# Kernel tuning notes

Measured on AMD Instinct MI355X. Metric: run time of the kernel, lower is better.

Reference implementation:

```python
"""Hybrid autoregressive decoder trunk: DEPTH post-norm (DeepNorm) layers.

Each layer: x <- LN(ALPHA*x + MixBlock(x)); x <- LN(ALPHA*x + SwiGLU(x)).
MixBlock: one combined input projection whose columns are partitioned among
  (A) S5 diagonal complex SSM (32 groups x 16 channels, 64 complex states/group) + weight GLU
  (B) Griffin recurrent branch: gelu gate * RG-LRU(causal depthwise conv4(x)), 8 heads
  (C) forgetting attention (FoX): 8 heads x 64, cumulative log-forget-gate logit bias,
      causal, swept in 128-query blocks
  plus 3 x D_MODEL per-channel merge-gate logits and 8 forget-gate logits.
Each branch is projected to D_MODEL, gated by sigmoid(gate_b), summed, then one
output projection.

Inputs: x (BATCH, SEQ, D_MODEL) float32; all parameters stacked on a leading DEPTH axis.
Output: (BATCH, SEQ, D_MODEL).
"""
import math
import jax, jax.numpy as jnp
from jax import lax
import numpy as np

D_MODEL = 1024
BATCH = 4
SEQ = 4096
DEPTH = 4

BRANCH_WIDTH = D_MODEL // 2
N_BRANCH = 3
S5_WIDTH = BRANCH_WIDTH
S5_GROUP = 16
S5_GROUPS = S5_WIDTH // S5_GROUP
S5_STATE = 64
S5_DT_MIN = 0.001
S5_DT_MAX = 0.1
LRU_WIDTH = BRANCH_WIDTH
LRU_HEADS = 8
LRU_HEAD_DIM = LRU_WIDTH // LRU_HEADS
LRU_C = 8.0
LRU_A_MIN = 0.9
LRU_A_MAX = 0.999
CONV_WIDTH = 4
FOX_HEAD_DIM = 64
FOX_HEADS = BRANCH_WIDTH // FOX_HEAD_DIM
FOX_WIDTH = FOX_HEADS * FOX_HEAD_DIM
FOX_FORGET_BIAS = 3.0
Q_BLOCK = 128
FFN_HIDDEN = ((8 * D_MODEL + 3 * 256 - 1) // (3 * 256)) * 256
ALPHA = (2.0 * DEPTH) ** 0.25
BETA = (8.0 * DEPTH) ** -0.25
LN_EPS = 1e-5
IN_SIZES = (S5_WIDTH, LRU_WIDTH, LRU_WIDTH, FOX_WIDTH, FOX_WIDTH, FOX_WIDTH, FOX_HEADS, N_BRANCH * D_MODEL)
IN_TOTAL = sum(IN_SIZES)


def _layer_norm(x, g, b):
    x32 = x.astype(jnp.float32)
    mu = jnp.mean(x32, axis=-1, keepdims=True)
    var = jnp.mean(jnp.square(x32 - mu), axis=-1, keepdims=True)
    y = (x32 - mu) * lax.rsqrt(var + LN_EPS) * g.astype(jnp.float32) + b.astype(jnp.float32)
    return y.astype(x.dtype)


def _linear_scan(a, b):
    """h_t = a_t * h_{t-1} + b_t along axis 1, h_{-1} = 0 (real or complex)."""
    def combine(left, right):
        a_l, b_l = left
        a_r, b_r = right
        return a_r * a_l, a_r * b_l + b_r
    _, h = lax.associative_scan(combine, (a, b), axis=1)
    return h


def _s5_branch(u, a_re, a_im, log_dt, b_re, b_im, c_re, c_im, d_skip, w_glu, b_glu):
    bsz, L, _ = u.shape
    f32 = jnp.float32
    ug = u.astype(f32).reshape(bsz, L, S5_GROUPS, S5_GROUP)
    lam = lax.complex(a_re.astype(f32), a_im.astype(f32))
    dt = jnp.exp(log_dt.astype(f32))[:, None]
    lam_bar = jnp.exp(lam * dt)
    b_c = lax.complex(b_re.astype(f32), b_im.astype(f32))
    b_bar = ((lam_bar - 1.0) / lam)[:, :, None] * b_c
    bu = jnp.einsum('blgc,gpc->blgp', ug.astype(jnp.complex64), b_bar)
    h = _linear_scan(jnp.broadcast_to(lam_bar, bu.shape), bu)
    c_c = lax.complex(c_re.astype(f32), c_im.astype(f32))
    y = jnp.einsum('blgp,gcp->blgc', h, c_c).real + d_skip.astype(f32).reshape(S5_GROUPS, S5_GROUP) * ug
    y = jax.nn.gelu(y.reshape(bsz, L, S5_WIDTH))
    y = y * jax.nn.sigmoid(y @ w_glu.astype(f32) + b_glu.astype(f32))
    return y.astype(u.dtype)


def _rglru_branch(xb, gate, conv_w, conv_b, w_a, b_a, w_x, b_x, lam):
    bsz, L, _ = xb.shape
    f32 = jnp.float32
    xp = jnp.pad(xb, ((0, 0), (CONV_WIDTH - 1, 0), (0, 0)))
    xc = conv_b + sum(conv_w[k] * xp[:, k:k + L] for k in range(CONV_WIDTH))
    xh = xc.reshape(bsz, L, LRU_HEADS, LRU_HEAD_DIM)
    r = jax.nn.sigmoid(jnp.einsum('blhi,hij->blhj', xh, w_a) + b_a).astype(f32)
    i = jax.nn.sigmoid(jnp.einsum('blhi,hij->blhj', xh, w_x) + b_x).astype(f32)
    log_a = -LRU_C * jax.nn.softplus(-lam.astype(f32).reshape(LRU_HEADS, LRU_HEAD_DIM)) * r
    a = jnp.exp(log_a)
    mult = jnp.sqrt(-jnp.expm1(2.0 * log_a))
    h = _linear_scan(a, mult * (i * xh.astype(f32)))
    y = jax.nn.gelu(gate.astype(f32)) * h.reshape(bsz, L, LRU_WIDTH)
    return y.astype(xb.dtype)


def _fox_branch(q, k, v, fg_logit, b_f):
    bsz, L, _ = q.shape
    f32 = jnp.float32
    q = q.reshape(bsz, L, FOX_HEADS, FOX_HEAD_DIM)
    k = k.reshape(bsz, L, FOX_HEADS, FOX_HEAD_DIM)
    v = v.reshape(bsz, L, FOX_HEADS, FOX_HEAD_DIM)
    log_f = jax.nn.log_sigmoid((fg_logit + b_f).astype(f32))
    cum = jnp.cumsum(log_f, axis=1).transpose(0, 2, 1)
    kpos = jnp.arange(L)
    scale = FOX_HEAD_DIM ** -0.5

    def one_block(blk):
        start = blk * Q_BLOCK
        qb = lax.dynamic_slice_in_dim(q, start, Q_BLOCK, axis=1)
        cq = lax.dynamic_slice_in_dim(cum, start, Q_BLOCK, axis=2)
        s = jnp.einsum('bqhd,bkhd->bhqk', qb, k).astype(f32) * scale
        s = s + cq[..., None] - cum[:, :, None, :]
        qpos = start + jnp.arange(Q_BLOCK)
        s = jnp.where(kpos[None, :] <= qpos[:, None], s, -jnp.inf)
        p = jax.nn.softmax(s, axis=-1)
        return jnp.einsum('bhqk,bkhd->bqhd', p.astype(v.dtype), v)

    out = lax.map(one_block, jnp.arange(L // Q_BLOCK))
    return out.transpose(1, 0, 2, 3, 4).reshape(bsz, L, FOX_WIDTH)


def setup_inputs(seed: int = 0) -> dict:
    key = jax.random.key(seed)
    ks = iter(jax.random.split(key, 40))
    f32 = jnp.float32

    def nrm(shape, scale):
        return scale * jax.random.normal(next(ks), shape, f32)

    n = jnp.arange(S5_STATE, dtype=f32)
    x = nrm((BATCH, SEQ, D_MODEL), 1.0)
    w_in = nrm((DEPTH, D_MODEL, IN_TOTAL), D_MODEL ** -0.5)
    b_f = FOX_FORGET_BIAS + nrm((DEPTH, FOX_HEADS), 0.1)
    b_gate = nrm((DEPTH, N_BRANCH * D_MODEL), 0.01)
    s5_a_re = -0.5 + nrm((DEPTH, S5_GROUPS, S5_STATE), 0.01)
    s5_a_im = math.pi * n + nrm((DEPTH, S5_GROUPS, S5_STATE), 0.01)
    s5_log_dt = jax.random.uniform(next(ks), (DEPTH, S5_GROUPS), f32, math.log(S5_DT_MIN), math.log(S5_DT_MAX))
    s5_b_re = nrm((DEPTH, S5_GROUPS, S5_STATE, S5_GROUP), (2 * S5_GROUP) ** -0.5)
    s5_b_im = nrm((DEPTH, S5_GROUPS, S5_STATE, S5_GROUP), (2 * S5_GROUP) ** -0.5)
    s5_c_re = nrm((DEPTH, S5_GROUPS, S5_GROUP, S5_STATE), (2 * S5_STATE) ** -0.5)
    s5_c_im = nrm((DEPTH, S5_GROUPS, S5_GROUP, S5_STATE), (2 * S5_STATE) ** -0.5)
    s5_d = nrm((DEPTH, S5_WIDTH), 1.0)
    s5_w_glu = nrm((DEPTH, S5_WIDTH, S5_WIDTH), S5_WIDTH ** -0.5)
    s5_b_glu = nrm((DEPTH, S5_WIDTH), 0.01)
    lru_conv_w = nrm((DEPTH, CONV_WIDTH, LRU_WIDTH), CONV_WIDTH ** -0.5)
    lru_conv_b = nrm((DEPTH, LRU_WIDTH), 0.01)
    lru_w_a = nrm((DEPTH, LRU_HEADS, LRU_HEAD_DIM, LRU_HEAD_DIM), LRU_HEAD_DIM ** -0.5)
    lru_b_a = nrm((DEPTH, LRU_HEADS, LRU_HEAD_DIM), 0.01)
    lru_w_x = nrm((DEPTH, LRU_HEADS, LRU_HEAD_DIM, LRU_HEAD_DIM), LRU_HEAD_DIM ** -0.5)
    lru_b_x = nrm((DEPTH, LRU_HEADS, LRU_HEAD_DIM), 0.01)
    a_c = jax.random.uniform(next(ks), (DEPTH, LRU_WIDTH), f32, LRU_A_MIN, LRU_A_MAX)
    sig = a_c ** (1.0 / LRU_C)
    lru_lambda = jnp.log(sig) - jnp.log1p(-sig)
    w_branch = nrm((DEPTH, N_BRANCH, BRANCH_WIDTH, D_MODEL), BRANCH_WIDTH ** -0.5)
    w_out = nrm((DEPTH, D_MODEL, D_MODEL), BETA * D_MODEL ** -0.5)
    ln1_g = 1.0 + nrm((DEPTH, D_MODEL), 0.01)
    ln1_b = nrm((DEPTH, D_MODEL), 0.01)
    w_ffn_gate = nrm((DEPTH, D_MODEL, FFN_HIDDEN), D_MODEL ** -0.5)
    w_ffn_up = nrm((DEPTH, D_MODEL, FFN_HIDDEN), D_MODEL ** -0.5)
    w_ffn_down = nrm((DEPTH, FFN_HIDDEN, D_MODEL), BETA * FFN_HIDDEN ** -0.5)
    ln2_g = 1.0 + nrm((DEPTH, D_MODEL), 0.01)
    ln2_b = nrm((DEPTH, D_MODEL), 0.01)
    return {"x": x, "w_in": w_in, "b_f": b_f, "b_gate": b_gate,
            "s5_a_re": s5_a_re, "s5_a_im": s5_a_im, "s5_log_dt": s5_log_dt,
            "s5_b_re": s5_b_re, "s5_b_im": s5_b_im, "s5_c_re": s5_c_re, "s5_c_im": s5_c_im,
            "s5_d": s5_d, "s5_w_glu": s5_w_glu, "s5_b_glu": s5_b_glu,
            "lru_conv_w": lru_conv_w, "lru_conv_b": lru_conv_b,
            "lru_w_a": lru_w_a, "lru_b_a": lru_b_a, "lru_w_x": lru_w_x, "lru_b_x": lru_b_x,
            "lru_lambda": lru_lambda, "w_branch": w_branch, "w_out": w_out,
            "ln1_g": ln1_g, "ln1_b": ln1_b,
            "w_ffn_gate": w_ffn_gate, "w_ffn_up": w_ffn_up, "w_ffn_down": w_ffn_down,
            "ln2_g": ln2_g, "ln2_b": ln2_b}


def reference(x, w_in, b_f, b_gate, s5_a_re, s5_a_im, s5_log_dt, s5_b_re, s5_b_im, s5_c_re, s5_c_im,
              s5_d, s5_w_glu, s5_b_glu, lru_conv_w, lru_conv_b, lru_w_a, lru_b_a, lru_w_x, lru_b_x,
              lru_lambda, w_branch, w_out, ln1_g, ln1_b, w_ffn_gate, w_ffn_up, w_ffn_down, ln2_g, ln2_b):
    split_at = np.cumsum(IN_SIZES)[:-1].tolist()
    bsz, L, _ = x.shape
    for l in range(DEPTH):
        z = x @ w_in[l]
        u_s5, x_lru, g_lru, q, k, v, fg, gate_logits = jnp.split(z, split_at, axis=-1)
        y_s5 = _s5_branch(u_s5, s5_a_re[l], s5_a_im[l], s5_log_dt[l], s5_b_re[l], s5_b_im[l],
                          s5_c_re[l], s5_c_im[l], s5_d[l], s5_w_glu[l], s5_b_glu[l])
        y_lru = _rglru_branch(x_lru, g_lru, lru_conv_w[l], lru_conv_b[l], lru_w_a[l], lru_b_a[l],
                              lru_w_x[l], lru_b_x[l], lru_lambda[l])
        y_fox = _fox_branch(q, k, v, fg, b_f[l])
        ys = jnp.stack([y_s5, y_lru, y_fox], axis=2)
        proj = jnp.einsum('blkc,kcd->blkd', ys, w_branch[l])
        gates = jax.nn.sigmoid(gate_logits + b_gate[l]).reshape(bsz, L, N_BRANCH, D_MODEL)
        mixed = jnp.sum(gates * proj, axis=2) @ w_out[l]
        x = _layer_norm(ALPHA * x + mixed, ln1_g[l], ln1_b[l])
        hid = jax.nn.silu(x @ w_ffn_gate[l]) * (x @ w_ffn_up[l])
        x = _layer_norm(ALPHA * x + hid @ w_ffn_down[l], ln2_g[l], ln2_b[l])
    return x
```

## Files before the change

### kernel.hip

```cpp
#include <hip/hip_runtime.h>
#include <hip/hip_cooperative_groups.h>
#include <cstdio>
#include <cstdint>
namespace cg = cooperative_groups;
namespace pg8 {
#define PG8_LAS __attribute__((address_space(3)))
typedef unsigned short bf16_t;
typedef short bf16x8 __attribute__((ext_vector_type(8)));
typedef float f32x4 __attribute__((ext_vector_type(4)));
typedef unsigned u32x4 __attribute__((ext_vector_type(4)));
constexpr int BM = 256, BK = 64, HALF = 128, HTB = HALF * BK * 2  , STAGE_BYTES = 8 * HTB, NXCD = 8, WGM = 8;

__host__ __device__ __forceinline__ int lds_byte(int r, int c) { const int st = (r >> 4) * 2 + (c >> 5), rr = r & 15, cc = c & 31, ob = rr * 64 + cc * 2; return st * 1024 + (ob ^ (((ob >> 9) & 1) << 5)); }
__host__ __device__ __forceinline__ void stage_rc(int b, int& R, int& C) { const int st = b / 1024, sb = b % 1024, swz = sb ^ (((sb >> 9) & 1) << 5); R = (st >> 1) * 16 + swz / 64; C = (st & 1) * 32 + (swz % 64) / 2; }
__host__ __device__ __forceinline__ int perm32(int rho) { const int n = rho >> 4, i = rho & 15; return 8 * (i >> 2) + 4 * n + (i & 3); }

struct Unit { int pm, pn; };
struct Gemm { const bf16_t* A; const bf16_t* Bt; int M, N, K; };

struct StaticOrder {
    int nM, nN, nwg, G, c;
    __host__ __device__ void init(int M, int N, int G_, int c_) { nM = M / BM; nN = N / BM; nwg = nM * nN; G = G_; c = c_; }
    __host__ __device__ bool next(int i, Unit& u) const {
        const long L = (long)i * G + c; if (L >= nwg) return false;
// ... 326 lines not shown
    unsigned char* ws = WSP(a);
    LAS float* scr = (LAS float*)(lds + wave * 16384);
    constexpr int I0 = 16 * 96, I1 = I0 + 16 * 96, I2 = I1 + 3 * 8 * 32, I3 = I2 + 16 * 32, I4 = I3 + 16 * 88, I5 = I4 + 16 * 88, I6 = I5 + 44 * 32, I7 = I6 + 8 * 16;
    for (int it = gw; it < I7; it += NGW) {
        if (it < I0) tr_item(INP(a, I_WIN) + (size_t)l * D * NINF, NINF, D, 0, 96, (bf16*)(ws + WS_WIN), 0, 0, scr, it, lane);
        else if (it < I1) tr_item(INP(a, I_WIN) + (size_t)l * D * NINF, NINF, D, 3080, 96, (bf16*)(ws + WS_WIN), 0, 3072, scr, it - I0, lane);
        else if (it < I2) { const int r = it - I1, k = r / 256; tr_item(INP(a, I_WBR) + (size_t)(l * 3 + k) * BW * D, D, BW, 0, 32, (bf16*)(ws + WS_WBR), 0, k * 1024, scr, r - k * 256, lane); }
        else if (it < I3) tr_item(INP(a, I_WOUT) + (size_t)l * D * D, D, D, 0, 32, (bf16*)(ws + WS_WOUT), 0, 0, scr, it - I2, lane);
        else if (it < I4) tr_item(INP(a, I_WFG) + (size_t)l * D * FF, FF, D, 0, 88, (bf16*)(ws + WS_WGU), 1, 0, scr, it - I3, lane);
        else if (it < I5) tr_item(INP(a, I_WFU) + (size_t)l * D * FF, FF, D, 0, 88, (bf16*)(ws + WS_WGU), 2, 0, scr, it - I4, lane);
        else if (it < I6) tr_item(INP(a, I_WFD) + (size_t)l * FF * D, D, FF, 0, 32, (bf16*)(ws + WS_WD), 0, 0, scr, it - I5, lane);
        else tr_item(INP(a, I_WGLU) + (size_t)l * BW * BW, BW, BW, 0, 16, (bf16*)(ws + WS_WGLU), 0, 0, scr, it - I6, lane);
    }
    { float* wfg = (float*)(ws + WS_WFG); const float* win = INP(a, I_WIN) + (size_t)l * D * NINF;
      for (int e = gw * 64 + lane; e < 8 * D; e += NGW * 64) { const int h = e >> 10, k = e & 1023; wfg[e] = win[(size_t)k * NINF + 3072 + h]; } }
    { bf16* wax = (bf16*)(ws + WS_WAX);
      for (int e = gw * 64 + lane; e < 8 * 2 * 64 * 64; e += NGW * 64) { const int h = e >> 13, gt = (e >> 12) & 1, j = (e >> 6) & 63, i = e & 63;
          const float* src = (gt ? INP(a, I_WX) : INP(a, I_WA)) + ((size_t)(l * 8 + h) * 64 + i) * 64 + j; wax[e] = (bf16)f2bf(*src); } }
    {
        bf16* KERN = (bf16*)(ws + WS_KERN); bf16* WB = (bf16*)(ws + WS_WB); bf16* WDD = (bf16*)(ws + WS_WDD); float* LAMC = (float*)(ws + WS_LAMC);
        LAS float* Tre = scr; LAS float* Tim = scr + 1024;
        for (int it = gw; it < 32 * 65; it += NGW) {
            const int g = it / 65, j = it - g * 65, p = lane;
            const float are = INP(a, I_ARE)[(l * 32 + g) * 64 + p], aim = INP(a, I_AIM)[(l * 32 + g) * 64 + p], dt = expf(INP(a, I_LOGDT)[l * 32 + g]);
            float lbr, lbi, er, ei;
            cexp_pow(are, aim, dt, 1, lbr, lbi);
            cexp_pow(are, aim, dt, j, er, ei);
            const float nr = lbr - 1.f, ni = lbi, den = 1.f / (are * are + aim * aim);
            const float cfr = (nr * are + ni * aim) * den, cfi = (ni * are - nr * aim) * den;
            if (j == 64) { LAMC[(g * 64 + p) * 2] = er; LAMC[(g * 64 + p) * 2 + 1] = ei; }
            const float* cre = INP(a, I_CRE) + (size_t)(l * 32 + g) * 16 * 64; const float* cim = INP(a, I_CIM) + (size_t)(l * 32 + g) * 16 * 64;
            if (j >= 1) {
                const int t = j - 1;
#pragma unroll 4
                for (int c = 0; c < 16; ++c) { const float cr = cre[c * 64 + p], ci = cim[c * 64 + p];
                    bf16* d = WDD + ((size_t)g * 1024 + t * 16 + c) * 128 + p;
                    d[0] = (bf16)f2bf(cr * er - ci * ei); d[64] = (bf16)f2bf(-(cr * ei + ci * er)); }
            }
            if (j <= 63) {
                const f32x4* brp = (const f32x4*)(INP(a, I_BRE) + ((size_t)(l * 32 + g) * 64 + p) * 16); const f32x4* bip = (const f32x4*)(INP(a, I_BIM) + ((size_t)(l * 32 + g) * 64 + p) * 16);
                const int s = 63 - j;
                bf16* wbr = WB + ((size_t)g * 128 + p) * 1024 + s * 16; bf16* wbi = WB + ((size_t)g * 128 + 64 + p) * 1024 + s * 16;
#pragma unroll
                for (int q = 0; q < 4; ++q) { const f32x4 br = brp[q], bi = bip[q]; f32x4 tr, ti;
#pragma unroll
                    for (int e = 0; e < 4; ++e) { const float bbr = cfr * br[e] - cfi * bi[e], bbi = cfr * bi[e] + cfi * br[e]; tr[e] = er * bbr - ei * bbi; ti[e] = er * bbi + ei * bbr; }
                    *(LAS f32x4*)(Tre + p * 16 + 4 * q) = tr; *(LAS f32x4*)(Tim + p * 16 + 4 * q) = ti;
                    v2u w; w.x = pk2(tr[0], tr[1]); w.y = pk2(tr[2], tr[3]); *(v2u*)(wbr + 4 * q) = w;
                    w.x = pk2(ti[0], ti[1]); w.y = pk2(ti[2], ti[3]); *(v2u*)(wbi + 4 * q) = w; }
                LDS_WAIT();
                const int c = lane >> 2, cq = lane & 3; f32x4 acc = {0.f, 0.f, 0.f, 0.f};
#pragma unroll 4
                for (int p4 = 0; p4 < 16; ++p4) { const f32x4 cr = *(const f32x4*)(cre + c * 64 + 4 * p4), ci = *(const f32x4*)(cim + c * 64 + 4 * p4);
#pragma unroll
                    for (int e = 0; e < 4; ++e) { const f32x4 tr = *(const LAS f32x4*)(Tre + (4 * p4 + e) * 16 + 4 * cq), ti = *(const LAS f32x4*)(Tim + (4 * p4 + e) * 16 + 4 * cq); acc = acc + tr * cr[e] - ti * ci[e]; } }
                v2u w; w.x = pk2(acc[0], acc[1]); w.y = pk2(acc[2], acc[3]);
                *(v2u*)(KERN + (((size_t)g * 64 + j) * 16 + c) * 16 + 4 * cq) = w;
                LDS_WAIT();
            }
        }
    }
}

__device__ __forceinline__ void ln_phase(const float* src, float* X, bf16* XN, const float* gam, const float* bet, int gw, int NGW, int lane) {
    asm volatile("" : "+v"(lane)); asm volatile("" : "+s"(gw));
    for (int m = gw; m < M; m += NGW) {
        const f32x4* xr = (const f32x4*)(src + (size_t)m * D) + lane;
        f32x4 v[4];
#pragma unroll
        for (int j = 0; j < 4; ++j) v[j] = xr[64 * j];
        if (gam) {
            float s = 0.f;
#pragma unroll
            for (int j = 0; j < 4; ++j) s += (v[j].x + v[j].y) + (v[j].z + v[j].w);
            const float mean = wave_sum(s) * (1.f / D); float s2 = 0.f;
#pragma unroll
            for (int j = 0; j < 4; ++j) { v[j] = v[j] - mean; s2 += (v[j].x * v[j].x + v[j].y * v[j].y) + (v[j].z * v[j].z + v[j].w * v[j].w); }
            const float rstd = 1.f / sqrtf(wave_sum(s2) * (1.f / D) + LN_EPS);
#pragma unroll
            for (int j = 0; j < 4; ++j) { const f32x4 gg = *((const f32x4*)gam + lane + 64 * j), bb = *((const f32x4*)bet + lane + 64 * j); v[j] = v[j] * rstd * gg + bb; }
        }
        f32x4* xo = (f32x4*)(X + (size_t)m * D) + lane; v2u* o8 = (v2u*)(XN + (size_t)m * D) + lane;
#pragma unroll
        for (int j = 0; j < 4; ++j) { xo[64 * j] = v[j]; v2u w; w.x = pk2(v[j].x, v[j].y); w.y = pk2(v[j].z, v[j].w); o8[64 * j] = w; }
    }
}

__device__ __forceinline__ void lru_local_item(const Args& a, int l, int item, LAS unsigned char* wl, int lane) {
    unsigned char* ws = WSP(a);
    const int h = item & 7, n = (item >> 3) & 63, b = item >> 9;
    const int ch = h * 64 + lane, fr = lane & 15, fq = lane >> 4;
    const bf16* XL = (const bf16*)(ws + WS_Z) + (size_t)1 * M * 512;
    bf16* HL = (bf16*)(ws + WS_XN); bf16* PP = HL + (size_t)M * 512;
    const bf16* WAX = (const bf16*)(ws + WS_WAX);
    bf16x8 Bf[2][4][2];
#pragma unroll
    for (int gt = 0; gt < 2; ++gt)
#pragma unroll
        for (int nt = 0; nt < 4; ++nt)
#pragma unroll
            for (int ks = 0; ks < 2; ++ks) Bf[gt][nt][ks] = *(const bf16x8*)(WAX + ((size_t)((h * 2 + gt) * 64 + 16 * nt + fr)) * 64 + 32 * ks + 8 * fq);
    const float* cwp = INP(a, I_CONVW) + (size_t)l * 4 * BW;
    const float cw0 = cwp[ch], cw1 = cwp[BW + ch], cw2 = cwp[2 * BW + ch], cw3 = cwp[3 * BW + ch], cb = INP(a, I_CONVB)[l * BW + ch];
    const float lamv = INP(a, I_LAM)[l * BW + ch];
    const float c8 = -8.f * log1pf(expf(-lamv));
    const float ba = INP(a, I_BA)[l * BW + ch], bx = INP(a, I_BX)[l * BW + ch];
    const size_t tok0 = (size_t)b * SEQ + n * 64;
    float xm3 = 0.f, xm2 = 0.f, xm1 = 0.f;
    if (n > 0) { xm3 = bf2f(XL[(tok0 - 3) * 512 + ch]); xm2 = bf2f(XL[(tok0 - 2) * 512 + ch]); xm1 = bf2f(XL[(tok0 - 1) * 512 + ch]); }
    LAS bf16* XC = (LAS bf16*)(wl + 2048);
    LAS float* RG = (LAS float*)(wl + 4352);
    float hloc = 0.f, P = 1.f;
    for (int mt = 0; mt < 4; ++mt) {
        float xc[16];
#pragma unroll
        for (int i = 0; i < 16; ++i) { const float xv = bf2f(XL[(tok0 + mt * 16 + i) * 512 + ch]); xc[i] = cb + cw0 * xm3 + cw1 * xm2 + cw2 * xm1 + cw3 * xv; xm3 = xm2; xm2 = xm1; xm1 = xv; XC[i * 72 + lane] = (bf16)f2bf(xc[i]); }
        LDS_WAIT();
        const bf16x8 A0 = *(const LAS bf16x8*)(XC + fr * 72 + 8 * fq), A1 = *(const LAS bf16x8*)(XC + fr * 72 + 32 + 8 * fq);
#pragma unroll
        for (int gt = 0; gt < 2; ++gt)
#pragma unroll
            for (int nt = 0; nt < 4; ++nt) { f32x4 acc = {0.f, 0.f, 0.f, 0.f};
                acc = __builtin_amdgcn_mfma_f32_16x16x32_bf16(A0, Bf[gt][nt][0], acc, 0, 0, 0);
                acc = __builtin_amdgcn_mfma_f32_16x16x32_bf16(A1, Bf[gt][nt][1], acc, 0, 0, 0);
#pragma unroll
                for (int e = 0; e < 4; ++e) RG[(gt * 16 + 4 * fq + e) * 64 + 16 * nt + fr] = acc[e]; }
        LDS_WAIT();
#pragma unroll
        for (int i = 0; i < 16; ++i) {
            const float ra = RG[i * 64 + lane] + ba, rx = RG[(16 + i) * 64 + lane] + bx;
            const float r = 1.f / (1.f + expf(-ra)), ig = 1.f / (1.f + expf(-rx));
            const float la = c8 * r, av = expf(la), mult = sqrtf(-expm1f(2.f * la));
            hloc = av * hloc + mult * ig * xc[i]; P *= av;
            const size_t o = (tok0 + mt * 16 + i) * 512 + ch;
            HL[o] = (bf16)f2bf(hloc); PP[o] = (bf16)f2bf(P);
        }
        LDS_WAIT();
    }
    float* AE = (float*)(ws + WS_AE); float* HE = (float*)(ws + WS_HE);
    AE[(size_t)(b * NCH + n) * 512 + ch] = P; HE[(size_t)(b * NCH + n) * 512 + ch] = hloc;
}
__device__ __forceinline__ void s5_intra_item(const Args& a, int item, LAS unsigned char* wl, int lane) {
    unsigned char* ws = WSP(a);
    const int g = item & 31, n = (item >> 5) & 63, b = item >> 11;
    const bf16* U2 = (const bf16*)(ws + WS_Z); const bf16* KERN = (const bf16*)(ws + WS_KERN); float* YI = (float*)(ws + WS_YI);
    LAS bf16* ut = (LAS bf16*)wl;
    const size_t tok0 = (size_t)b * SEQ + n * 64;
    { const v4u* src = (const v4u*)(U2 + ((size_t)g * M + tok0 + lane) * 16); const v4u x0 = src[0], x1 = src[1];
      *(LAS v4u*)(ut + (64 + lane) * 16) = x0; *(LAS v4u*)(ut + (64 + lane) * 16 + 8) = x1; }
    LDS_WAIT();
    const int fr = lane & 15, fq = lane >> 4;
    f32x4 acc[4];
#pragma unroll
    for (int mt = 0; mt < 4; ++mt) {
        acc[mt] = (f32x4){0.f, 0.f, 0.f, 0.f};
#pragma unroll 2
        for (int slab = 0; slab < 8 * (mt + 1); ++slab) {
            const int j = 2 * slab + (fq >> 1);
            const bf16x8 A = *(const LAS bf16x8*)(ut + (64 + 16 * mt + fr - j) * 16 + 8 * (fq & 1));
            const bf16x8 B = *(const bf16x8*)(KERN + (((size_t)g * 64 + j) * 16 + fr) * 16 + 8 * (fq & 1));
            acc[mt] = __builtin_amdgcn_mfma_f32_16x16x32_bf16(A, B, acc[mt], 0, 0, 0);
        }
    }
#pragma unroll
    for (int mt = 0; mt < 4; ++mt)
#pragma unroll
        for (int i = 0; i < 4; ++i) YI[(tok0 + 16 * mt + 4 * fq + i) * 512 + g * 16 + fr] = acc[mt][i];
    LDS_WAIT();
}
__device__ __forceinline__ void s5_state_item(const Args& a, int item, int lane) {
    unsigned char* ws = WSP(a);
    const int rt = item & 15, g = item >> 4, b = rt >> 2, n0 = 16 * (rt & 3);
    const bf16* U2 = (const bf16*)(ws + WS_Z); const bf16* WB = (const bf16*)(ws + WS_WB); float* S = (float*)(ws + WS_S);
    const int fr = lane & 15, fq = lane >> 4;
    f32x4 acc[8];
#pragma unroll
    for (int nt = 0; nt < 8; ++nt) acc[nt] = (f32x4){0.f, 0.f, 0.f, 0.f};
#pragma unroll 2
    for (int slab = 0; slab < 32; ++slab) {
        const int s = 2 * slab + (fq >> 1);
        const size_t tok = (size_t)b * SEQ + (n0 + fr) * 64 + s;
        const bf16x8 A = *(const bf16x8*)(U2 + ((size_t)g * M + tok) * 16 + 8 * (fq & 1));
#pragma unroll
        for (int nt = 0; nt < 8; ++nt) { const bf16x8 B = *(const bf16x8*)(WB + ((size_t)g * 128 + 16 * nt + fr) * 1024 + 32 * slab + 8 * fq); acc[nt] = __builtin_amdgcn_mfma_f32_16x16x32_bf16(A, B, acc[nt], 0, 0, 0); }
    }
#pragma unroll
    for (int nt = 0; nt < 8; ++nt)
#pragma unroll
        for (int i = 0; i < 4; ++i) S[((size_t)(b * NCH + n0 + 4 * fq + i) * 32 + g) * 128 + 16 * nt + fr] = acc[nt][i];
}
__device__ __forceinline__ void fg_row(const Args& a, int l, int m, LAS unsigned char* lds, int lane) {
    const f32x4* xr = (const f32x4*)(a.out + (size_t)m * D) + lane;
    f32x4 v[4];
#pragma unroll
    for (int j = 0; j < 4; ++j) v[j] = xr[64 * j];
    const LAS f32x4* wf = (const LAS f32x4*)lds + lane;
    float mine = 0.f;
#pragma unroll
    for (int h = 0; h < 8; ++h) { float s = 0.f;
#pragma unroll
        for (int j = 0; j < 4; ++j) { const f32x4 w = wf[h * 256 + 64 * j]; s += (v[j].x * w.x + v[j].y * w.y) + (v[j].z * w.z + v[j].w * w.w); }
        s = wave_sum(s); if (lane == h) mine = s; asm volatile("" ::: "memory"); }
    if (lane < 8) { const float z = mine + INP(a, I_BF)[l * 8 + lane]; const float lf = fminf(z, 0.f) - log1pf(expf(-fabsf(z)));
        const int b = m >> 12, t = m & 4095; ((float*)(WSP(a) + WS_LOGF))[(size_t)(b * 8 + lane) * SEQ + t] = lf * LOG2E; }
}
__device__ __forceinline__ void slot_a(const Args& a, int l, LAS unsigned char* lds, int gw, int NGW, int wave, int lane, int tid) {
    asm volatile("" : "+v"(lane), "+v"(tid)); asm volatile("" : "+s"(wave), "+s"(gw));
    LAS unsigned char* wl = lds + 32768 + wave * 12800;
    { const f32x4* src = (const f32x4*)(WSP(a) + WS_WFG); LAS f32x4* dst = (LAS f32x4*)lds; for (int i = tid; i < 2048; i += 512) dst[i] = src[i]; }
    { LAS bf16* ut = (LAS bf16*)wl; const v4u z = {0u, 0u, 0u, 0u}; *(LAS v4u*)(ut + lane * 16) = z; *(LAS v4u*)(ut + lane * 16 + 8) = z; }
    LDS_WAIT(); __syncthreads();
#ifndef NO_LRU
    for (int it = gw; it < NB * NCH * 8; it += NGW) lru_local_item(a, l, it, wl, lane);
#endif
#ifndef NO_S5
    for (int it = gw; it < NB * NCH * 32; it += NGW) s5_intra_item(a, it, wl, lane);
    for (int it = gw; it < 4 * 512; it += NGW) if ((it & 3) == 0) s5_state_item(a, it >> 2, lane);
#endif
#ifndef NO_FG
    for (int m = gw; m < M; m += NGW) fg_row(a, l, m, lds, lane);
#endif
}

__device__ __forceinline__ void s5_carry_item(const Args& a, int l, int item, LAS unsigned char* lds, int wave, int lane) {
    unsigned char* ws = WSP(a);
    const int rt = item & 15, g = item >> 4, b = rt >> 2, n0 = 16 * (rt & 3);
    const bf16* U2 = (const bf16*)(ws + WS_Z); const bf16* WDD = (const bf16*)(ws + WS_WDD); const float* S = (const float*)(ws + WS_S);
    const float* YI = (const float*)(ws + WS_YI); bf16* YS = (bf16*)(ws + WS_YS);
    LAS bf16* Hs = (LAS bf16*)(lds + 65536 + wave * 4096);
    const float lcr = ((const float*)(ws + WS_LAMC))[(g * 64 + lane) * 2], lci = ((const float*)(ws + WS_LAMC))[(g * 64 + lane) * 2 + 1];
    float hr = 0.f, hi_ = 0.f;
    for (int m = 0; m < n0 + 16; ++m) {
        if (m >= n0) { Hs[(m - n0) * 128 + lane] = (bf16)f2bf(hr); Hs[(m - n0) * 128 + 64 + lane] = (bf16)f2bf(hi_); }
        const float* sp = S + ((size_t)(b * NCH + m) * 32 + g) * 128;
        const float sr = sp[lane], si = sp[64 + lane];
        const float nr = lcr * hr - lci * hi_ + sr, ni = lcr * hi_ + lci * hr + si; hr = nr; hi_ = ni;
    }
    LDS_WAIT();
    const int fr = lane & 15, fq = lane >> 4;
    bf16x8 Af[4];
#pragma unroll
    for (int s = 0; s < 4; ++s) Af[s] = *(const LAS bf16x8*)(Hs + fr * 128 + 32 * s + 8 * fq);
    const float dsk = INP(a, I_SD)[l * BW + g * 16 + fr];
#pragma unroll 2
    for (int nt = 0; nt < 64; ++nt) {
        f32x4 acc = {0.f, 0.f, 0.f, 0.f};
#pragma unroll
        for (int s = 0; s < 4; ++s) { const bf16x8 B = *(const bf16x8*)(WDD + ((size_t)g * 1024 + 16 * nt + fr) * 128 + 32 * s + 8 * fq); acc = __builtin_amdgcn_mfma_f32_16x16x32_bf16(Af[s], B, acc, 0, 0, 0); }
#pragma unroll
        for (int i = 0; i < 4; ++i) { const size_t tok = (size_t)b * SEQ + (n0 + 4 * fq + i) * 64 + nt;
            const float uu = bf2f(U2[((size_t)g * M + tok) * 16 + fr]);
            const float y = YI[tok * 512 + g * 16 + fr] + acc[i] + dsk * uu;
            YS[tok * 512 + g * 16 + fr] = (bf16)f2bf(gelu_tanh(y)); }
    }
    LDS_WAIT();
}
__device__ __forceinline__ void lru_apply_item(const Args& a, int item, int lane) {
    unsigned char* ws = WSP(a);
    const int h = item & 7, n = (item >> 3) & 63, b = item >> 9;
    const int ch = h * 64 + lane;
    const bf16* HL = (const bf16*)(ws + WS_XN); const bf16* PP = HL + (size_t)M * 512;
    const bf16* GL = (const bf16*)(ws + WS_Z) + (size_t)2 * M * 512;
    bf16* Y1 = (bf16*)(ws + WS_Y) + (size_t)M * 512;
    const float* AE = (const float*)(ws + WS_AE); const float* HE = (const float*)(ws + WS_HE);
    float hin = 0.f;
    for (int m = 0; m < n; ++m) hin = AE[(size_t)(b * NCH + m) * 512 + ch] * hin + HE[(size_t)(b * NCH + m) * 512 + ch];
    const size_t tok0 = (size_t)b * SEQ + n * 64;
#pragma unroll 8
    for (int t = 0; t < 64; ++t) { const size_t o = (tok0 + t) * 512 + ch;
        const float hv = bf2f(HL[o]) + bf2f(PP[o]) * hin;
        Y1[o] = (bf16)f2bf(gelu_tanh(bf2f(GL[o])) * hv); }
}
__device__ __forceinline__ void attn_pair(const Args& a, int b, int h, int s, LAS unsigned char* lds, int wave, int lane, int tid) {
    unsigned char* ws = WSP(a);
    const bf16* Q = (const bf16*)(ws + WS_Z) + (size_t)3 * M * 512; const bf16* K = Q + (size_t)M * 512; const bf16* V = K + (size_t)M * 512;
    bf16* O = (bf16*)(ws + WS_Y) + (size_t)2 * M * 512;
    LAS float* cum = (LAS float*)lds; LAS bf16* Ks = (LAS bf16*)(lds + 16384); LAS bf16* Vt = (LAS bf16*)(lds + 16384 + 9216); LAS float* wsum = (LAS float*)(lds + 16384 + 18432);
    const int r32 = lane & 31, hi = lane >> 5;
    __syncthreads();
    {
        const float* src = (const float*)(ws + WS_LOGF) + (size_t)(b * 8 + h) * SEQ + tid * 8;
        const f32x4 a0 = *(const f32x4*)src, a1 = *(const f32x4*)(src + 4);
        float v[8] = {a0.x, a0.y, a0.z, a0.w, a1.x, a1.y, a1.z, a1.w};
#pragma unroll
        for (int i = 1; i < 8; ++i) v[i] += v[i - 1];
        float incl = v[7];
#pragma unroll
        for (int o = 1; o < 64; o <<= 1) { const float t = __shfl_up(incl, o); if (lane >= o) incl += t; }
        if (lane == 63) wsum[wave] = incl;
        LDS_WAIT(); __syncthreads();
        float off = incl - v[7];
        for (int w = 0; w < wave; ++w) off += wsum[w];
        f32x4 o0 = {v[0] + off, v[1] + off, v[2] + off, v[3] + off}, o1 = {v[4] + off, v[5] + off, v[6] + off, v[7] + off};
        *(LAS f32x4*)(cum + tid * 8) = o0; *(LAS f32x4*)(cum + tid * 8 + 4) = o1;
    }
    LDS_WAIT(); __syncthreads();
    for (int uu = 0; uu < 2; ++uu) {
        const int qb = uu == 0 ? s : 15 - s, q0 = qb * 256;
        const int qrow = q0 + wave * 32 + r32;
        const size_t qtok = (size_t)b * SEQ + qrow;
        bf16x8 qf[4];
#pragma unroll
        for (int ds = 0; ds < 4; ++ds) qf[ds] = *(const bf16x8*)(Q + qtok * 512 + h * 64 + ds * 16 + hi * 8);
        const float cq = cum[qrow];
        float mrun = -1e30f, lrun = 0.f;
        f32x16 o[2];
#pragma unroll
        for (int r = 0; r < 16; ++r) { o[0][r] = 0.f; o[1][r] = 0.f; }
        const int NT = 4 * (qb + 1);
        for (int j = 0; j < NT; ++j) {
            __syncthreads();
            { const int row = tid >> 3, chk = tid & 7; const size_t tok = (size_t)b * SEQ + 64 * j + row;
              const v4u kk = *(const v4u*)(K + tok * 512 + h * 64 + chk * 8); *(LAS v4u*)(Ks + row * 72 + chk * 8) = kk;
              const v4u vv = *(const v4u*)(V + tok * 512 + h * 64 + chk * 8);
              LAS bf16* vd = Vt + (chk * 8) * 72 + row;
              vd[0] = (bf16)(vv.x & 0xffffu); vd[72] = (bf16)(vv.x >> 16); vd[144] = (bf16)(vv.y & 0xffffu); vd[216] = (bf16)(vv.y >> 16);
              vd[288] = (bf16)(vv.z & 0xffffu); vd[360] = (bf16)(vv.z >> 16); vd[432] = (bf16)(vv.w & 0xffffu); vd[504] = (bf16)(vv.w >> 16); }
            LDS_WAIT(); __syncthreads();
            if (64 * j <= q0 + wave * 32 + 31) {
                f32x16 p0, p1;
#pragma unroll
                for (int r = 0; r < 16; ++r) { p0[r] = 0.f; p1[r] = 0.f; }
#pragma unroll
                for (int ds = 0; ds < 4; ++ds) {
                    const bf16x8 k0 = *(const LAS bf16x8*)(Ks + r32 * 72 + ds * 16 + hi * 8);
                    const bf16x8 k1 = *(const LAS bf16x8*)(Ks + (32 + r32) * 72 + ds * 16 + hi * 8);
                    p0 = __builtin_amdgcn_mfma_f32_32x32x16_bf16(k0, qf[ds], p0, 0, 0, 0);
                    p1 = __builtin_amdgcn_mfma_f32_32x32x16_bf16(k1, qf[ds], p1, 0, 0, 0);
                }
                const bool diag = (64 * j + 63 > q0 + wave * 32);
                float mx = -1e30f;
#pragma unroll
                for (int r4 = 0; r4 < 4; ++r4) {
                    const int kvb = 64 * j + 8 * r4 + 4 * hi;
                    const f32x4 c0 = *(const LAS f32x4*)(cum + kvb), c1 = *(const LAS f32x4*)(cum + kvb + 32);
#pragma unroll
                    for (int e = 0; e < 4; ++e) { const int r = 4 * r4 + e;
                        float s0 = p0[r] + (cq - c0[e]), s1 = p1[r] + (cq - c1[e]);
                        if (diag) { if (kvb + e > qrow) s0 = -1e30f; if (kvb + e + 32 > qrow) s1 = -1e30f; }
                        p0[r] = s0; p1[r] = s1; mx = fmaxf(mx, fmaxf(s0, s1)); }
                }
                mx = fmaxf(mx, __shfl_xor(mx, 32));
                const float mnew = fmaxf(mrun, mx), alpha = __builtin_amdgcn_exp2f(mrun - mnew);
                float psum = 0.f;
#pragma unroll
                for (int r = 0; r < 16; ++r) { p0[r] = __builtin_amdgcn_exp2f(p0[r] - mnew); p1[r] = __builtin_amdgcn_exp2f(p1[r] - mnew); psum += p0[r] + p1[r]; }
                lrun = lrun * alpha + psum; mrun = mnew;
#pragma unroll
                for (int r = 0; r < 16; ++r) { o[0][r] *= alpha; o[1][r] *= alpha; }
                bf16x8 pk[4];
#pragma unroll
                for (int sl = 0; sl < 4; ++sl) {
                    v4u w;
                    if (sl < 2) { const int r0 = 8 * (sl & 1); w.x = pk2(p0[r0], p0[r0 + 1]); w.y = pk2(p0[r0 + 2], p0[r0 + 3]); w.z = pk2(p0[r0 + 4], p0[r0 + 5]); w.w = pk2(p0[r0 + 6], p0[r0 + 7]); }
                    else { const int r0 = 8 * (sl & 1); w.x = pk2(p1[r0], p1[r0 + 1]); w.y = pk2(p1[r0 + 2], p1[r0 + 3]); w.z = pk2(p1[r0 + 4], p1[r0 + 5]); w.w = pk2(p1[r0 + 6], p1[r0 + 7]); }
                    pk[sl] = __builtin_bit_cast(bf16x8, w);
                }
#pragma unroll
                for (int db = 0; db < 2; ++db)
#pragma unroll
                    for (int sl = 0; sl < 4; ++sl) {
                        const LAS bf16* vp = Vt + (32 * db + r32) * 72 + 16 * sl + 4 * hi;
                        const v2u lo = *(const LAS v2u*)vp, hh = *(const LAS v2u*)(vp + 8);
                        v4u w; w.x = lo.x; w.y = lo.y; w.z = hh.x; w.w = hh.y;
                        o[db] = __builtin_amdgcn_mfma_f32_32x32x16_bf16(__builtin_bit_cast(bf16x8, w), pk[sl], o[db], 0, 0, 0);
                    }
            }
        }
        lrun += __shfl_xor(lrun, 32);
        const float inv = 1.f / lrun;
#pragma unroll
        for (int db = 0; db < 2; ++db)
#pragma unroll
            for (int r4 = 0; r4 < 4; ++r4) { const int d = 32 * db + 8 * r4 + 4 * hi;
                v2u w; w.x = pk2(o[db][4 * r4] * inv, o[db][4 * r4 + 1] * inv); w.y = pk2(o[db][4 * r4 + 2] * inv, o[db][4 * r4 + 3] * inv);
                *(v2u*)(O + qtok * 512 + h * 64 + d) = w; }
    }
}
__device__ __forceinline__ void slot_b(const Args& a, int l, LAS unsigned char* lds, int gw, int NGW, int vcu, int G, int wave, int lane, int tid) {
    asm volatile("" : "+v"(lane), "+v"(tid)); asm volatile("" : "+s"(wave), "+s"(gw), "+s"(vcu));
#ifndef NO_B12
    for (int it = gw; it < NB * NCH * 8; it += NGW) lru_apply_item(a, it, lane);
    for (int it = gw; it < 4 * 512; it += NGW) if ((it & 3) == 0) s5_carry_item(a, l, it >> 2, lds, wave, lane);
#endif
#ifndef NO_ATTN
    for (int p = vcu; p < 256; p += G) attn_pair(a, p >> 6, (p >> 3) & 7, p & 7, lds, wave, lane, tid);
#endif
}

template <class Epi, class Sched, bool A_, bool B_> __device__ __forceinline__ void gemm_stub(LAS unsigned char*, const pg8::Gemm, const Sched&, const Epi&) {}
#if defined(NO_GEMM) || defined(NO_G1)
#define GEMMCALL_G1 gemm_stub
#else
#define GEMMCALL_G1 pg8::gemm_phase
#endif
#if defined(NO_GEMM) || defined(NO_GLU)
#define GEMMCALL_GLU gemm_stub
#else
#define GEMMCALL_GLU pg8::gemm_phase
#endif
#if defined(NO_GEMM) || defined(NO_G2)
#define GEMMCALL_G2 gemm_stub
#else
#define GEMMCALL_G2 pg8::gemm_phase
#endif
#if defined(NO_GEMM) || defined(NO_G3)
#define GEMMCALL_G3 gemm_stub
#else
#define GEMMCALL_G3 pg8::gemm_phase
#endif
#if defined(NO_GEMM) || defined(NO_G4)
#define GEMMCALL_G4 gemm_stub
#else
#define GEMMCALL_G4 pg8::gemm_phase
#endif
#if defined(NO_GEMM) || defined(NO_G5)
#define GEMMCALL_G5 gemm_stub
#else
#define GEMMCALL_G5 pg8::gemm_phase
#endif
#define XB_TMO      128
#define XB_XCNT(j)  (256  + 64 * (j))
#define XB_XSUB(j)  (1280 + 64 * (j))
#define XB_XGEN(j)  (2304 + 64 * (j))
#define XB_TOP      3328
#define XB_TOPGEN   3392
#define XCD_BAR_WORDS 3456
#define XB_SPIN_CAP (1u << 18)

__device__ __forceinline__ unsigned xb_ld(unsigned* p)              { return __hip_atomic_load(p, __ATOMIC_RELAXED, __HIP_MEMORY_SCOPE_AGENT); }
__device__ __forceinline__ unsigned xb_add(unsigned* p, unsigned v) { return __hip_atomic_fetch_add(p, v, __ATOMIC_RELAXED, __HIP_MEMORY_SCOPE_AGENT); }
__device__ __forceinline__ unsigned xb_xcc_id() { return (unsigned)__builtin_amdgcn_s_getreg((3 << 11) | 20) & 0xFu; }
#define XB_SPIN(cond, bar) do { unsigned _sp = 0; while (cond) { __builtin_amdgcn_s_sleep(1); \
    if ((++_sp & 255u) == 0u) { if (xb_ld(&(bar)[XB_TMO])) break; if (_sp > XB_SPIN_CAP) { atomicAdd(&(bar)[XB_TMO], 1u); break; } } } } while (0)

struct XcdBarrier {
    unsigned* bar; unsigned x;
    volatile LAS unsigned* st;
};

__device__ __forceinline__ XcdBarrier xcd_barrier_post(unsigned* bar, volatile LAS unsigned* st) {
    XcdBarrier b; b.bar = bar; b.x = xb_xcc_id(); b.st = st;
    if (threadIdx.x == 0) (void)xb_add(&bar[XB_XCNT(b.x)], 1u);
    return b;
}
__device__ __forceinline__ void xcd_barrier_complete(unsigned* bar, unsigned x, unsigned& nloc, unsigned& nx) {
    const unsigned G = gridDim.x * gridDim.y * gridDim.z;
    unsigned sum, cnt, mine, sp = 0u;
    for (;;) {
        sum = 0u; cnt = 0u; mine = 0u;
#pragma unroll
        for (unsigned j = 0; j < 16; ++j) { const unsigned c = xb_ld(&bar[XB_XCNT(j)]); sum += c; cnt += (c > 0u) ? 1u : 0u; mine = (j == x) ? c : mine; }
        if (sum == G) break;
        __builtin_amdgcn_s_sleep(1);
        if ((++sp & 255u) == 0u) { if (xb_ld(&bar[XB_TMO])) break; if (sp > XB_SPIN_CAP) { atomicAdd(&bar[XB_TMO], 1u); break; } }
    }
    nloc = mine > 0u ? mine : 1u; nx = cnt > 0u ? cnt : 1u;
}

__device__ __forceinline__ void xcd_barrier(const XcdBarrier& b) {
    asm volatile("s_waitcnt vmcnt(0)" ::: "memory");
    __syncthreads();
    if (threadIdx.x == 0) {
        unsigned* bar = b.bar;
        __builtin_amdgcn_s_waitcnt(0);
        unsigned nloc = b.st[0], nx = b.st[1];
        if (nloc == 0u) { xcd_barrier_complete(bar, b.x, nloc, nx); b.st[0] = nloc; b.st[1] = nx; }
        const unsigned old = xb_add(&bar[XB_XSUB(b.x)], 1u);
        const unsigned gen = old / nloc;
        if (old + 1u == (gen + 1u) * nloc) {
            __builtin_amdgcn_fence(__ATOMIC_RELEASE, "agent");
            asm volatile("s_waitcnt vmcnt(0)" ::: "memory");
            const unsigned og = xb_add(&bar[XB_TOP], 1u);
            const unsigned tg = og / nx;
            if (og + 1u == (tg + 1u) * nx) xb_add(&bar[XB_TOPGEN], 1u);
            else XB_SPIN(xb_ld(&bar[XB_TOPGEN]) == tg, bar);
            __builtin_amdgcn_fence(__ATOMIC_ACQUIRE, "agent");
            xb_add(&bar[XB_XGEN(b.x)], 1u);
            asm volatile("s_waitcnt vmcnt(0)" ::: "memory");
        } else {
            XB_SPIN(xb_ld(&bar[XB_XGEN(b.x)]) == gen, bar);
            __builtin_amdgcn_fence(__ATOMIC_ACQUIRE, "agent");
            asm volatile("s_waitcnt vmcnt(0)" ::: "memory");
        }
    }
    __syncthreads();
}


#define GRIDSYNC() xcd_barrier(xbar)
__global__ void __launch_bounds__(NWAVES * 64, 2) fwd_kernel(Args a) {
    extern __shared__ __attribute__((aligned(16))) unsigned char lds_raw[];
    cg::grid_group grid = cg::this_grid();
    LAS unsigned char* lds = (LAS unsigned char*)lds_raw;
    const int tid = threadIdx.x, lane = tid & 63, wave = __builtin_amdgcn_readfirstlane(tid >> 6);
    const int G = gridDim.x, bx = blockIdx.x;
    const int vcu = (G % 8 == 0) ? (bx % 8) * (G / 8) + bx / 8 : bx;
    const int gw = bx * NWAVES + wave, NGW = G * NWAVES;
    unsigned char* ws0 = WSP(a);
    bf16* XN0 = (bf16*)(ws0 + WS_XN);

    volatile LAS unsigned* xst = (volatile LAS unsigned*)(lds + LDS_BYTES - 64);
    if (tid < 2) xst[tid] = 0u;
    __syncthreads();
    const XcdBarrier xbar = xcd_barrier_post((unsigned*)a.ws, xst);
    ln_phase(INP(a, I_X), a.out, XN0, nullptr, nullptr, gw, NGW, lane);
#ifndef NO_CONV
    convert_phase(a, 0, lds, gw, NGW, wave, lane);
#endif
    grid.sync();

    for (int l = 0; l < DEPTH; ++l) {
        {
            unsigned char* ws = WSP(a); bf16* XN = (bf16*)(ws + WS_XN); (void)XN;
            pg8::Gemm g{XN, (const bf16*)(ws + WS_WIN), M, NIN, D}; pg8::StaticOrder S; S.init(M, NIN, G, bx);
            EpiG1 E{(bf16*)(ws + WS_Z), (bf16*)(ws + WS_G), INP(a, I_BGATE) + (size_t)l * 3072};
            GEMMCALL_G1<EpiG1, pg8::StaticOrder, true, true>(lds, g, S, E);
        }
        GRIDSYNC();
        slot_a(a, l, lds, gw, NGW, wave, lane, tid);
        GRIDSYNC();
        slot_b(a, l, lds, gw, NGW, vcu, G, wave, lane, tid);
        GRIDSYNC();
        {
            unsigned char* ws = WSP(a); bf16* XN = (bf16*)(ws + WS_XN); (void)XN;
            pg8::Gemm g{(const bf16*)(ws + WS_YS), (const bf16*)(ws + WS_WGLU), M, BW, BW}; pg8::StaticOrder S; S.init(M, BW, G, bx);
            EpiGlu E{(const bf16*)(ws + WS_YS), (bf16*)(ws + WS_Y), INP(a, I_BGLU) + (size_t)l * BW};
            GEMMCALL_GLU<EpiGlu, pg8::StaticOrder, true, true>(lds, g, S, E);
        }
        GRIDSYNC();
        {
            unsigned char* ws = WSP(a); bf16* XN = (bf16*)(ws + WS_XN); (void)XN;
            pg8::Gemm g{(const bf16*)(ws + WS_Y), (const bf16*)(ws + WS_WBR), 3 * M, 3 * D, BW}; OrderG2 S; S.base.init(M, D, G, bx);
            EpiG2 E{(const bf16*)(ws + WS_G), (float*)(ws + WS_Z + 32 * MiB), (bf16*)(ws + WS_Z)};
            GEMMCALL_G2<EpiG2, OrderG2, true, true>(lds, g, S, E);
        }
// ... 53 lines not shown
```

Baseline: 5.650 ms.

## Split S5 state/carry work 4x across waves, restructure intra MFMA loop, prefetch attention KV

Previously only one in four work items did anything in the S5 state and carry loops. Each item now computes a quarter of the output columns, so all 2048 items carry work. The S5 intra-chunk MFMA loop is reordered so each batch of kernel B-fragments is loaded once and reused across all remaining M-tiles. The attention K/V tile loads are software-pipelined one iteration ahead, and several scan loops get unroll pragmas. In exchange, the carry item now repeats the serial state recurrence four times, and prefetching raises register pressure.

```diff
diff --git a/kernel.hip b/kernel.hip
--- a/kernel.hip
+++ b/kernel.hip
@@ -502,15 +502,21 @@
     const int fr = lane & 15, fq = lane >> 4;
     f32x4 acc[4];
 #pragma unroll
-    for (int mt = 0; mt < 4; ++mt) {
-        acc[mt] = (f32x4){0.f, 0.f, 0.f, 0.f};
-#pragma unroll 2
-        for (int slab = 0; slab < 8 * (mt + 1); ++slab) {
-            const int j = 2 * slab + (fq >> 1);
-            const bf16x8 A = *(const LAS bf16x8*)(ut + (64 + 16 * mt + fr - j) * 16 + 8 * (fq & 1));
-            const bf16x8 B = *(const bf16x8*)(KERN + (((size_t)g * 64 + j) * 16 + fr) * 16 + 8 * (fq & 1));
-            acc[mt] = __builtin_amdgcn_mfma_f32_16x16x32_bf16(A, B, acc[mt], 0, 0, 0);
-        }
+    for (int mt = 0; mt < 4; ++mt) acc[mt] = (f32x4){0.f, 0.f, 0.f, 0.f};
+    const bf16* kb = KERN + (((size_t)g * 64 + (fq >> 1)) * 16 + fr) * 16 + 8 * (fq & 1);
+    const LAS bf16* ab = ut + (64 + fr - (fq >> 1)) * 16 + 8 * (fq & 1);
+#pragma unroll
+    for (int sg = 0; sg < 4; ++sg) {
+        bf16x8 Bq[8];
+#pragma unroll
+        for (int q = 0; q < 8; ++q) Bq[q] = *(const bf16x8*)(kb + (size_t)(8 * sg + q) * 512);
+#pragma unroll
+        for (int q = 0; q < 8; ++q)
+#pragma unroll
+            for (int mt = sg; mt < 4; ++mt) {
+                const bf16x8 A = *(const LAS bf16x8*)(ab + (16 * mt - 2 * (8 * sg + q)) * 16);
+                acc[mt] = __builtin_amdgcn_mfma_f32_16x16x32_bf16(A, Bq[q], acc[mt], 0, 0, 0);
+            }
     }
 #pragma unroll
     for (int mt = 0; mt < 4; ++mt)
@@ -520,24 +526,24 @@
 }
 __device__ __forceinline__ void s5_state_item(const Args& a, int item, int lane) {
     unsigned char* ws = WSP(a);
-    const int rt = item & 15, g = item >> 4, b = rt >> 2, n0 = 16 * (rt & 3);
+    const int q = item & 3, rt = (item >> 2) & 15, g = item >> 6, b = rt >> 2, n0 = 16 * (rt & 3);
     const bf16* U2 = (const bf16*)(ws + WS_Z); const bf16* WB = (const bf16*)(ws + WS_WB); float* S = (float*)(ws + WS_S);
     const int fr = lane & 15, fq = lane >> 4;
-    f32x4 acc[8];
-#pragma unroll
-    for (int nt = 0; nt < 8; ++nt) acc[nt] = (f32x4){0.f, 0.f, 0.f, 0.f};
-#pragma unroll 2
+    f32x4 acc[2];
+    acc[0] = (f32x4){0.f, 0.f, 0.f, 0.f}; acc[1] = (f32x4){0.f, 0.f, 0.f, 0.f};
+    const bf16* ap = U2 + ((size_t)g * M + (size_t)b * SEQ + (n0 + fr) * 64 + (fq >> 1)) * 16 + 8 * (fq & 1);
+    const bf16* bp = WB + ((size_t)g * 128 + 32 * q + fr) * 1024 + 8 * fq;
+#pragma unroll 8
     for (int slab = 0; slab < 32; ++slab) {
-        const int s = 2 * slab + (fq >> 1);
-        const size_t tok = (size_t)b * SEQ + (n0 + fr) * 64 + s;
-        const bf16x8 A = *(const bf16x8*)(U2 + ((size_t)g * M + tok) * 16 + 8 * (fq & 1));
-#pragma unroll
-        for (int nt = 0; nt < 8; ++nt) { const bf16x8 B = *(const bf16x8*)(WB + ((size_t)g * 128 + 16 * nt + fr) * 1024 + 32 * slab + 8 * fq); acc[nt] = __builtin_amdgcn_mfma_f32_16x16x32_bf16(A, B, acc[nt], 0, 0, 0); }
-    }
-#pragma unroll
-    for (int nt = 0; nt < 8; ++nt)
-#pragma unroll
-        for (int i = 0; i < 4; ++i) S[((size_t)(b * NCH + n0 + 4 * fq + i) * 32 + g) * 128 + 16 * nt + fr] = acc[nt][i];
+        const bf16x8 A = *(const bf16x8*)(ap + slab * 32);
+        const bf16x8 B0 = *(const bf16x8*)(bp + slab * 32), B1 = *(const bf16x8*)(bp + 16 * 1024 + slab * 32);
+        acc[0] = __builtin_amdgcn_mfma_f32_16x16x32_bf16(A, B0, acc[0], 0, 0, 0);
+        acc[1] = __builtin_amdgcn_mfma_f32_16x16x32_bf16(A, B1, acc[1], 0, 0, 0);
+    }
+#pragma unroll
+    for (int nt = 0; nt < 2; ++nt)
+#pragma unroll
+        for (int i = 0; i < 4; ++i) S[((size_t)(b * NCH + n0 + 4 * fq + i) * 32 + g) * 128 + 32 * q + 16 * nt + fr] = acc[nt][i];
 }
 __device__ __forceinline__ void fg_row(const Args& a, int l, int m, LAS unsigned char* lds, int lane) {
     const f32x4* xr = (const f32x4*)(a.out + (size_t)m * D) + lane;
@@ -565,7 +571,7 @@
 #endif
 #ifndef NO_S5
     for (int it = gw; it < NB * NCH * 32; it += NGW) s5_intra_item(a, it, wl, lane);
-    for (int it = gw; it < 4 * 512; it += NGW) if ((it & 3) == 0) s5_state_item(a, it >> 2, lane);
+    for (int it = gw; it < 4 * 512; it += NGW) s5_state_item(a, it, lane);
 #endif
 #ifndef NO_FG
     for (int m = gw; m < M; m += NGW) fg_row(a, l, m, lds, lane);
@@ -574,12 +580,13 @@
 
 __device__ __forceinline__ void s5_carry_item(const Args& a, int l, int item, LAS unsigned char* lds, int wave, int lane) {
     unsigned char* ws = WSP(a);
-    const int rt = item & 15, g = item >> 4, b = rt >> 2, n0 = 16 * (rt & 3);
+    const int q = item & 3, rt = (item >> 2) & 15, g = item >> 6, b = rt >> 2, n0 = 16 * (rt & 3);
     const bf16* U2 = (const bf16*)(ws + WS_Z); const bf16* WDD = (const bf16*)(ws + WS_WDD); const float* S = (const float*)(ws + WS_S);
     const float* YI = (const float*)(ws + WS_YI); bf16* YS = (bf16*)(ws + WS_YS);
     LAS bf16* Hs = (LAS bf16*)(lds + 65536 + wave * 4096);
     const float lcr = ((const float*)(ws + WS_LAMC))[(g * 64 + lane) * 2], lci = ((const float*)(ws + WS_LAMC))[(g * 64 + lane) * 2 + 1];
     float hr = 0.f, hi_ = 0.f;
+#pragma unroll 8
     for (int m = 0; m < n0 + 16; ++m) {
         if (m >= n0) { Hs[(m - n0) * 128 + lane] = (bf16)f2bf(hr); Hs[(m - n0) * 128 + 64 + lane] = (bf16)f2bf(hi_); }
         const float* sp = S + ((size_t)(b * NCH + m) * 32 + g) * 128;
@@ -592,8 +599,8 @@
 #pragma unroll
     for (int s = 0; s < 4; ++s) Af[s] = *(const LAS bf16x8*)(Hs + fr * 128 + 32 * s + 8 * fq);
     const float dsk = INP(a, I_SD)[l * BW + g * 16 + fr];
-#pragma unroll 2
-    for (int nt = 0; nt < 64; ++nt) {
+#pragma unroll 4
+    for (int nt = 16 * q; nt < 16 * q + 16; ++nt) {
         f32x4 acc = {0.f, 0.f, 0.f, 0.f};
 #pragma unroll
         for (int s = 0; s < 4; ++s) { const bf16x8 B = *(const bf16x8*)(WDD + ((size_t)g * 1024 + 16 * nt + fr) * 128 + 32 * s + 8 * fq); acc = __builtin_amdgcn_mfma_f32_16x16x32_bf16(Af[s], B, acc, 0, 0, 0); }
@@ -614,6 +621,7 @@
     bf16* Y1 = (bf16*)(ws + WS_Y) + (size_t)M * 512;
     const float* AE = (const float*)(ws + WS_AE); const float* HE = (const float*)(ws + WS_HE);
     float hin = 0.f;
+#pragma unroll 8
     for (int m = 0; m < n; ++m) hin = AE[(size_t)(b * NCH + m) * 512 + ch] * hin + HE[(size_t)(b * NCH + m) * 512 + ch];
     const size_t tok0 = (size_t)b * SEQ + n * 64;
 #pragma unroll 8
@@ -658,15 +666,17 @@
 #pragma unroll
         for (int r = 0; r < 16; ++r) { o[0][r] = 0.f; o[1][r] = 0.f; }
         const int NT = 4 * (qb + 1);
+        const int srow = tid >> 3, schk = tid & 7;
+        const bf16* kvp = K + ((size_t)b * SEQ + srow) * 512 + h * 64 + schk * 8;
+        v4u kk = *(const v4u*)kvp, vv = *(const v4u*)(kvp + (size_t)M * 512);
         for (int j = 0; j < NT; ++j) {
             __syncthreads();
-            { const int row = tid >> 3, chk = tid & 7; const size_t tok = (size_t)b * SEQ + 64 * j + row;
-              const v4u kk = *(const v4u*)(K + tok * 512 + h * 64 + chk * 8); *(LAS v4u*)(Ks + row * 72 + chk * 8) = kk;
-              const v4u vv = *(const v4u*)(V + tok * 512 + h * 64 + chk * 8);
-              LAS bf16* vd = Vt + (chk * 8) * 72 + row;
+            { *(LAS v4u*)(Ks + srow * 72 + schk * 8) = kk;
+              LAS bf16* vd = Vt + (schk * 8) * 72 + srow;
               vd[0] = (bf16)(vv.x & 0xffffu); vd[72] = (bf16)(vv.x >> 16); vd[144] = (bf16)(vv.y & 0xffffu); vd[216] = (bf16)(vv.y >> 16);
               vd[288] = (bf16)(vv.z & 0xffffu); vd[360] = (bf16)(vv.z >> 16); vd[432] = (bf16)(vv.w & 0xffffu); vd[504] = (bf16)(vv.w >> 16); }
             LDS_WAIT(); __syncthreads();
+            if (j + 1 < NT) { const bf16* np = kvp + (size_t)(j + 1) * 64 * 512; kk = *(const v4u*)np; vv = *(const v4u*)(np + (size_t)M * 512); }
             if (64 * j <= q0 + wave * 32 + 31) {
                 f32x16 p0, p1;
 #pragma unroll
@@ -731,7 +741,7 @@
     asm volatile("" : "+v"(lane), "+v"(tid)); asm volatile("" : "+s"(wave), "+s"(gw), "+s"(vcu));
 #ifndef NO_B12
     for (int it = gw; it < NB * NCH * 8; it += NGW) lru_apply_item(a, it, lane);
-    for (int it = gw; it < 4 * 512; it += NGW) if ((it & 3) == 0) s5_carry_item(a, l, it >> 2, lds, wave, lane);
+    for (int it = gw; it < 4 * 512; it += NGW) s5_carry_item(a, l, it, lds, wave, lane);
 #endif
 #ifndef NO_ATTN
     for (int p = vcu; p < 256; p += G) attn_pair(a, p >> 6, (p >> 3) & 7, p & 7, lds, wave, lane, tid);
```

Result: faster. 4.974 ms (-12.0%).
